# Kernel tuning notes

Hardware: AMD Instinct MI355X
Metric: run time of the kernel (lower is better)

Reference implementation:

```python
"""Two-layer hybrid streaming-encoder trunk with sandwich RMSNorm.

Layer 0 (even): one combined input projection feeds two parallel head groups:
  A) LFM2-style gated short convolution  y = B * conv3(C * h)  (1024 channels, 8 groups of 128)
  B) chunked attention over the own chunk + 8 previous chunks with a clipped
     relative-position bias per head (8 heads x 128)
  Outputs are concatenated and sent through one output projection.
Layer 1 (odd): one combined input projection feeds two parallel head groups:
  C) HGRN2 gated linear recurrence with state expansion and a per-layer lower
     bound on the forget gate (8 heads, expand 128, dv 128), chunkwise form
  D) GLA linear attention with a low-rank data-dependent decay
     (4 heads, dk 128, dv 256), chunkwise form
  Outputs are concatenated and sent through one output projection.
Every layer: h += RMSNorm_post(mixer(RMSNorm_pre(h))); h += RMSNorm_post(MLP(RMSNorm_pre(h)))
with a squared-ReLU MLP of hidden width 4*D_MODEL.

Input x: (BATCH, SEQ, D_MODEL) float32.  Output: (BATCH, SEQ, D_MODEL).
"""
import jax, jax.numpy as jnp
from jax import lax
import numpy as np

D_MODEL = 2048
BATCH = 4
SEQ = 4096
DEPTH = 2

CHUNK = 64
EPS = 1e-6
MIX_HALF = D_MODEL // 2

CONV_WIDTH = 3
CONV_DIM = MIX_HALF
ATT_HEADS = 8
ATT_HEAD_DIM = MIX_HALF // ATT_HEADS
ATT_PAST_CHUNKS = 8
ATT_BAND = (ATT_PAST_CHUNKS + 1) * CHUNK
REL_CLIP = 256
REL_TABLE = (CHUNK - 1) + REL_CLIP + 1

HGRN_HEADS = 8
HGRN_EXPAND = 128
HGRN_DK_TOTAL = HGRN_HEADS * HGRN_EXPAND
HGRN_DV_TOTAL = MIX_HALF
HGRN_DV = HGRN_DV_TOTAL // HGRN_HEADS
GLA_HEADS = 4
GLA_DV_TOTAL = MIX_HALF
GLA_DK_TOTAL = GLA_DV_TOTAL // 2
GLA_DK = GLA_DK_TOTAL // GLA_HEADS
GLA_DV = GLA_DV_TOTAL // GLA_HEADS
GLA_GATE_RANK = 16
GLA_GATE_NORMALIZER = 16.0

EVEN_SIZES = (CONV_DIM, CONV_DIM, CONV_DIM, MIX_HALF, MIX_HALF, MIX_HALF)
ODD_SIZES = (HGRN_DK_TOTAL, HGRN_DK_TOTAL, HGRN_DV_TOTAL, HGRN_DV_TOTAL,
             GLA_DK_TOTAL, GLA_DK_TOTAL, GLA_DV_TOTAL, GLA_DV_TOTAL, GLA_GATE_RANK)
EVEN_IN = 3 * CONV_DIM + 3 * MIX_HALF
ODD_IN = 2 * HGRN_DK_TOTAL + 2 * HGRN_DV_TOTAL + 2 * GLA_DK_TOTAL + 2 * GLA_DV_TOTAL + GLA_GATE_RANK
D_FF = 4 * D_MODEL
N_EVEN = (DEPTH + 1) // 2
N_ODD = DEPTH // 2


def rmsnorm(x, g):
    x32 = x.astype(jnp.float32)
    y = x32 * lax.rsqrt(jnp.mean(x32 * x32, axis=-1, keepdims=True) + EPS)
    return (y * g.astype(jnp.float32)).astype(x.dtype)


def split_cols(t, sizes):
    idx = [int(v) for v in np.cumsum(sizes)[:-1]]
    return jnp.split(t, idx, axis=-1)


def short_conv_mixer(b_gate, c_gate, h, conv_w):
    u = c_gate * h
    s = u.shape[1]
    up = jnp.pad(u, ((0, 0), (CONV_WIDTH - 1, 0), (0, 0)))
    y = conv_w[0] * up[:, 0:s]
    for j in range(1, CONV_WIDTH):
        y = y + conv_w[j] * up[:, j:j + s]
    return b_gate * y


def chunked_band_attention(q, k, v, rel_bias):
    b, s, h, dh = q.shape
    nc = s // CHUNK
    pad = ((0, 0), (ATT_PAST_CHUNKS * CHUNK, 0), (0, 0), (0, 0))
    kp = jnp.pad(k, pad).reshape(b, nc + ATT_PAST_CHUNKS, CHUNK, h, dh)
    vp = jnp.pad(v, pad).reshape(b, nc + ATT_PAST_CHUNKS, CHUNK, h, dh)
    k_band = jnp.concatenate([kp[:, j:j + nc] for j in range(ATT_PAST_CHUNKS + 1)], axis=2)
    v_band = jnp.concatenate([vp[:, j:j + nc] for j in range(ATT_PAST_CHUNKS + 1)], axis=2)
    qc = q.reshape(b, nc, CHUNK, h, dh)
    scores = jnp.einsum('bnqhd,bnkhd->bhnqk', qc, k_band).astype(jnp.float32) * (dh ** -0.5)
    qi = np.arange(CHUNK)[:, None]
    ki = np.arange(ATT_BAND)[None, :]
    rel = ATT_PAST_CHUNKS * CHUNK + qi - ki
    idx = np.clip(rel, -(CHUNK - 1), REL_CLIP) + (CHUNK - 1)
    bias = rel_bias[:, idx].astype(jnp.float32)
    valid = (np.arange(nc)[:, None] + ki // CHUNK) >= ATT_PAST_CHUNKS
    scores = scores + bias[None, :, None]
    scores = jnp.where(valid[None, None, :, None, :], scores, -1e30)
    p = jax.nn.softmax(scores, axis=-1).astype(v.dtype)
    o = jnp.einsum('bhnqk,bnkhd->bnqhd', p, v_band)
    return o.reshape(b, s, h * dh)


def chunk_gated_recurrence(q, k, v, log_a):
    out_dtype = v.dtype
    b, s, h, dk = q.shape
    dv = v.shape[-1]
    nc = s // CHUNK

    def to_chunks(t):
        return t.astype(jnp.float32).reshape(b, nc, CHUNK, h, t.shape[-1]).transpose(1, 0, 3, 2, 4)

    qc, kc, vc = to_chunks(q), to_chunks(k), to_chunks(v)
    bc = jnp.cumsum(to_chunks(log_a), axis=3)
    causal = np.tril(np.ones((CHUNK, CHUNK), dtype=bool))[:, :, None]

    def step(state, inp):
        q_, k_, v_, b_ = inp
        diff = b_[:, :, :, None, :] - b_[:, :, None, :, :]
        decay = jnp.exp(jnp.where(causal, diff, -jnp.inf))
        scores = jnp.einsum('bhtd,bhsd,bhtsd->bhts', q_, k_, decay)
        o = jnp.einsum('bhts,bhse->bhte', scores, v_) + jnp.einsum('bhtd,bhde->bhte', q_ * jnp.exp(b_), state)
        b_last = b_[:, :, -1:, :]
        state = jnp.exp(b_last[:, :, 0, :])[..., None] * state + jnp.einsum('bhsd,bhse->bhde', k_ * jnp.exp(b_last - b_), v_)
        return state, o

    s0 = jnp.zeros((b, h, dk, dv), jnp.float32)
    _, o = lax.scan(step, s0, (qc, kc, vc, bc))
    return o.transpose(1, 0, 3, 2, 4).reshape(b, s, h, dv).astype(out_dtype)


def hgrn2_mixer(q_raw, f_raw, i_raw, g_raw, lb, norm_g):
    b, s, _ = q_raw.shape
    q = jax.nn.silu(q_raw).reshape(b, s, HGRN_HEADS, HGRN_EXPAND)
    f = lb + (1.0 - lb) * jax.nn.sigmoid(f_raw.astype(jnp.float32))
    log_f = jnp.log(f).reshape(b, s, HGRN_HEADS, HGRN_EXPAND)
    k = (1.0 - f).reshape(b, s, HGRN_HEADS, HGRN_EXPAND)
    i = i_raw.reshape(b, s, HGRN_HEADS, HGRN_DV)
    o = chunk_gated_recurrence(q, k, i, log_f)
    o = rmsnorm(o, norm_g.reshape(HGRN_HEADS, HGRN_DV)).reshape(b, s, HGRN_DV_TOTAL)
    return o * jax.nn.silu(g_raw)


def gla_mixer(q_raw, k_raw, v_raw, r_raw, a_lr, wa2, ba, norm_g):
    b, s, _ = q_raw.shape
    q = q_raw.reshape(b, s, GLA_HEADS, GLA_DK) * (GLA_DK ** -0.5)
    k = k_raw.reshape(b, s, GLA_HEADS, GLA_DK)
    v = v_raw.reshape(b, s, GLA_HEADS, GLA_DV)
    log_a = jax.nn.log_sigmoid((a_lr @ wa2 + ba).astype(jnp.float32)) / GLA_GATE_NORMALIZER
    o = chunk_gated_recurrence(q, k, v, log_a.reshape(b, s, GLA_HEADS, GLA_DK))
    o = rmsnorm(o, norm_g.reshape(GLA_HEADS, GLA_DV)).reshape(b, s, GLA_DV_TOTAL)
    return o * jax.nn.silu(r_raw)


def setup_inputs(seed: int = 0) -> dict:
    key = jax.random.key(seed)
    ks = jax.random.split(key, 16)
    f32 = jnp.float32
    nrm = lambda k, shape, sc: jax.random.normal(k, shape, f32) * sc
    return {
        "x": nrm(ks[0], (BATCH, SEQ, D_MODEL), 1.0),
        "norm_g": 1.0 + nrm(ks[1], (DEPTH, 4, D_MODEL), 0.02),
        "even_w_in": nrm(ks[2], (N_EVEN, D_MODEL, EVEN_IN), D_MODEL ** -0.5),
        "even_conv_w": nrm(ks[3], (N_EVEN, CONV_WIDTH, CONV_DIM), CONV_WIDTH ** -0.5),
        "even_rel_bias": nrm(ks[4], (N_EVEN, ATT_HEADS, REL_TABLE), 0.1),
        "even_w_out": nrm(ks[5], (N_EVEN, D_MODEL, D_MODEL), D_MODEL ** -0.5),
        "odd_w_in": nrm(ks[6], (N_ODD, D_MODEL, ODD_IN), D_MODEL ** -0.5),
        "hgrn_lb": nrm(ks[7], (DEPTH, HGRN_DK_TOTAL), 0.5),
        "hgrn_norm_g": 1.0 + nrm(ks[8], (N_ODD, HGRN_DV_TOTAL), 0.02),
        "gla_wa2": nrm(ks[9], (N_ODD, GLA_GATE_RANK, GLA_DK_TOTAL), GLA_GATE_RANK ** -0.5),
        "gla_ba": nrm(ks[10], (N_ODD, GLA_DK_TOTAL), 0.01),
        "gla_norm_g": 1.0 + nrm(ks[11], (N_ODD, GLA_DV_TOTAL), 0.02),
        "odd_w_out": nrm(ks[12], (N_ODD, D_MODEL, D_MODEL), D_MODEL ** -0.5),
        "mlp_w1": nrm(ks[13], (DEPTH, D_MODEL, D_FF), D_MODEL ** -0.5),
        "mlp_w2": nrm(ks[14], (DEPTH, D_FF, D_MODEL), D_FF ** -0.5),
    }


def reference(x, norm_g, even_w_in, even_conv_w, even_rel_bias, even_w_out,
              odd_w_in, hgrn_lb, hgrn_norm_g, gla_wa2, gla_ba, gla_norm_g, odd_w_out,
              mlp_w1, mlp_w2):
    b, s, _ = x.shape
    lb_soft = jax.nn.softmax(hgrn_lb.astype(jnp.float32), axis=0)
    lb_all = jnp.cumsum(lb_soft, axis=0) - lb_soft[0]
    h = x
    for l in range(DEPTH):
        g = norm_g[l]
        u = rmsnorm(h, g[0])
        if l % 2 == 0:
            e = l // 2
            proj = u @ even_w_in[e]
            b_gate, c_gate, hc, q, k, v = split_cols(proj, EVEN_SIZES)
            ya = short_conv_mixer(b_gate, c_gate, hc, even_conv_w[e])
            shp = (b, s, ATT_HEADS, ATT_HEAD_DIM)
            yb = chunked_band_attention(q.reshape(shp), k.reshape(shp), v.reshape(shp), even_rel_bias[e])
            y = jnp.concatenate([ya, yb], axis=-1) @ even_w_out[e]
        else:
            o_i = l // 2
            proj = u @ odd_w_in[o_i]
            hq, hf, hi, hg, gq, gk, gv, gr, ga = split_cols(proj, ODD_SIZES)
            yc = hgrn2_mixer(hq, hf, hi, hg, lb_all[l], hgrn_norm_g[o_i])
            yd = gla_mixer(gq, gk, gv, gr, ga, gla_wa2[o_i], gla_ba[o_i], gla_norm_g[o_i])
            y = jnp.concatenate([yc, yd], axis=-1) @ odd_w_out[o_i]
        h = h + rmsnorm(y, g[1])
        u = rmsnorm(h, g[2])
        z = jnp.square(jax.nn.relu(u @ mlp_w1[l])) @ mlp_w2[l]
        h = h + rmsnorm(z, g[3])
    return h
```

## Files before the change

kernel.hip:

```cpp
#include <hip/hip_runtime.h>
#include <hip/hip_cooperative_groups.h>
#include <cstdio>
namespace cg = cooperative_groups;

#ifndef ONE_LAUNCH
#define ONE_LAUNCH 1
#endif

typedef unsigned short bf16_t;
typedef short bf16x8 __attribute__((ext_vector_type(8)));
typedef float f32x4 __attribute__((ext_vector_type(4)));
typedef unsigned u32x4 __attribute__((ext_vector_type(4)));
typedef unsigned u32x2 __attribute__((ext_vector_type(2)));
#define LAS __attribute__((address_space(3)))

constexpr int DM = 2048, NTOK = 16384, SEQ = 4096, DFF = 8192;
constexpr int LDE = 5120;
constexpr int LDO = 5376;
constexpr float EPS = 1e-6f;

constexpr size_t WS_WOUT = 0;
constexpr size_t WS_W1 = 8388608;
constexpr size_t WS_W2 = WS_W1 + 33554432;
constexpr size_t WS_U = WS_W2 + 33554432;
// ... 269 lines not shown
    for (int row0 = gw; row0 < NTOK; row0 += 2 * NGW) {
        f32x4 h[2][4][2]; u32x4 yw[2][4], hw[2][4];
#pragma unroll
        for (int rr = 0; rr < 2; ++rr) { const size_t rb = (size_t)(row0 + rr * NGW) * DM;
#pragma unroll
            for (int j = 0; j < 4; ++j) { const int col = 512 * j + 8 * lane;
                if (MODE == 0) { h[rr][j][0] = *(const f32x4*)(xin + rb + col); h[rr][j][1] = *(const f32x4*)(xin + rb + col + 4); }
                else { hw[rr][j] = *(const u32x4*)(hb + rb + col); yw[rr][j] = *(const u32x4*)(ysrc + rb + col); } } }
#pragma unroll
        for (int rr = 0; rr < 2; ++rr) {
            const int row = row0 + rr * NGW; const size_t rb = (size_t)row * DM;
            if (MODE != 0) {
                float y[4][8]; float ss = 0.f;
#pragma unroll
                for (int j = 0; j < 4; ++j) {
#pragma unroll
                    for (int e = 0; e < 4; ++e) { y[j][2 * e] = __uint_as_float(yw[rr][j][e] << 16); y[j][2 * e + 1] = __uint_as_float(yw[rr][j][e] & 0xffff0000u);
                        h[rr][j][e >> 1][(2 * e) & 3] = __uint_as_float(hw[rr][j][e] << 16); h[rr][j][e >> 1][(2 * e + 1) & 3] = __uint_as_float(hw[rr][j][e] & 0xffff0000u); }
#pragma unroll
                    for (int e = 0; e < 8; ++e) ss += y[j][e] * y[j][e]; }
                const float rs = rsqrtf(wave_sum(ss) * (1.f / DM) + EPS);
#pragma unroll
                for (int j = 0; j < 4; ++j) { const int col = 512 * j + 8 * lane; const f32x4 ga = *(const f32x4*)(g1 + col), gb = *(const f32x4*)(g1 + col + 4);
#pragma unroll
                    for (int e = 0; e < 4; ++e) { h[rr][j][0][e] += y[j][e] * rs * ga[e]; h[rr][j][1][e] += y[j][4 + e] * rs * gb[e]; }
                    if (MODE == 2) { *(f32x4*)(out + rb + col) = h[rr][j][0]; *(f32x4*)(out + rb + col + 4) = h[rr][j][1]; } }
            }
            if (MODE != 2) {
                float ss = 0.f;
#pragma unroll
                for (int j = 0; j < 4; ++j)
#pragma unroll
                    for (int e = 0; e < 4; ++e) ss += h[rr][j][0][e] * h[rr][j][0][e] + h[rr][j][1][e] * h[rr][j][1][e];
                const float sst = wave_sum(ss);
                if (lane == 0) rsout[row] = sst;
#pragma unroll
                for (int j = 0; j < 4; ++j) { const int col = 512 * j + 8 * lane;
                    u32x4 o; o.x = pk2(h[rr][j][0][0], h[rr][j][0][1]); o.y = pk2(h[rr][j][0][2], h[rr][j][0][3]);
                    o.z = pk2(h[rr][j][1][0], h[rr][j][1][1]); o.w = pk2(h[rr][j][1][2], h[rr][j][1][3]);
                    *(u32x4*)(hb + rb + col) = o; }
            }
        }
    }
}

__device__ __forceinline__ void conv_phase(const bf16_t* __restrict__ P, const float* __restrict__ cw, bf16_t* __restrict__ ycat) {
    const int nthr = gridDim.x * 512;
#pragma unroll 2
    for (int it = blockIdx.x * 512 + threadIdx.x; it < NTOK * 128; it += nthr) {
        const int t = it >> 7, c0 = (it & 127) * 8, tp = t & (SEQ - 1);
        const bf16_t* row = P + (size_t)t * LDE + c0;
        const u32x4 bg = *(const u32x4*)(row), c2 = *(const u32x4*)(row + 1024), h2 = *(const u32x4*)(row + 2048);
        u32x4 c1 = (u32x4){0, 0, 0, 0}, h1 = c1, cz = c1, hz = c1;
        if (tp >= 1) { c1 = *(const u32x4*)(row - LDE + 1024); h1 = *(const u32x4*)(row - LDE + 2048); }
        if (tp >= 2) { cz = *(const u32x4*)(row - 2 * LDE + 1024); hz = *(const u32x4*)(row - 2 * LDE + 2048); }
        float o[8];
#pragma unroll
        for (int e = 0; e < 8; ++e) {
            const int sh = (e & 1) ? 0 : 16; const int w = e >> 1;
            auto get = [&](const u32x4& v) { return __uint_as_float((v[w] << sh) & 0xffff0000u); };
            const float u2 = get(c2) * get(h2), u1 = get(c1) * get(h1), u0 = get(cz) * get(hz);
            const float y = cw[c0 + e] * u0 + cw[1024 + c0 + e] * u1 + cw[2048 + c0 + e] * u2;
            o[e] = get(bg) * y;
        }
        u32x4 w; w.x = pk2(o[0], o[1]); w.y = pk2(o[2], o[3]); w.z = pk2(o[4], o[5]); w.w = pk2(o[6], o[7]);
        *(u32x4*)(ycat + (size_t)t * DM + c0) = w;
    }
}

__device__ __forceinline__ void attn_phase(unsigned char* smem, const bf16_t* __restrict__ P, const bf16_t* __restrict__ VT, const float* __restrict__ relb, bf16_t* __restrict__ ycat) {
    const int tid = threadIdx.x, lane = tid & 63, wave = tid >> 6, half = wave >> 2, w4 = wave & 3, ltid = tid & 255, r = lane & 15, q8 = lane >> 4;
    unsigned char* base = smem + half * 47616;
    bf16_t* kS = (bf16_t*)base;
    bf16_t* vS = (bf16_t*)(base + 17408);
    bf16_t* pS = (bf16_t*)(base + 35840);
    float* bS = (float*)(base + 45056);
    const float scale = 0.08838834764831845f * 1.4426950408889634f;
    for (int pair = blockIdx.x; pair < 1024; pair += gridDim.x) {
        const int hp = pair & 3, n = (pair >> 2) & 63, b = pair >> 8, head = hp * 2 + half;
        const int tok0 = b * SEQ + n * 64;
        __syncthreads();
        for (int i = ltid; i < 640; i += 256) bS[i] = relb[head * 320 + (i < 319 ? i : 319)] * 1.4426950408889634f;
        bf16x8 qf[4];
        { const bf16_t* qp = P + (size_t)(tok0 + 16 * w4 + r) * LDE + 3072 + head * 128 + 8 * q8;
#pragma unroll
          for (int kk = 0; kk < 4; ++kk) qf[kk] = *(const bf16x8*)(qp + 32 * kk); }
        float m[4], l[4]; f32x4 o[8];
#pragma unroll
        for (int j = 0; j < 4; ++j) { m[j] = -1e30f; l[j] = 0.f; }
#pragma unroll
        for (int i = 0; i < 8; ++i) o[i] = (f32x4){0.f, 0.f, 0.f, 0.f};
        const int js0 = (n < 8 ? 8 - n : 0);
        u32x4 kreg[4], vreg[4];
        { const int ktok0 = tok0 + (js0 - 8) * 64;
#pragma unroll
          for (int i = 0; i < 4; ++i) { const int ch = ltid + 256 * i;
              kreg[i] = *(const u32x4*)(P + (size_t)(ktok0 + (ch >> 4)) * LDE + 4096 + head * 128 + (ch & 15) * 8);
              vreg[i] = *(const u32x4*)(VT + (size_t)(head * 128 + (ch >> 3)) * NTOK + ktok0 + (ch & 7) * 8); } }
        for (int js = js0; js <= 8; ++js) {
            __syncthreads();
#pragma unroll
            for (int i = 0; i < 4; ++i) { const int ch = ltid + 256 * i;
                *(u32x4*)(kS + (ch >> 4) * 136 + (ch & 15) * 8) = kreg[i];
                *(u32x4*)(vS + (ch >> 3) * 72 + (ch & 7) * 8) = vreg[i]; }
            __syncthreads();
            if (js < 8) { const int ktok0 = tok0 + (js + 1 - 8) * 64;
#pragma unroll
                for (int i = 0; i < 4; ++i) { const int ch = ltid + 256 * i;
                    kreg[i] = *(const u32x4*)(P + (size_t)(ktok0 + (ch >> 4)) * LDE + 4096 + head * 128 + (ch & 15) * 8);
                    vreg[i] = *(const u32x4*)(VT + (size_t)(head * 128 + (ch >> 3)) * NTOK + ktok0 + (ch & 7) * 8); } }
            f32x4 s[4];
#pragma unroll
            for (int nt = 0; nt < 4; ++nt) { s[nt] = (f32x4){0.f, 0.f, 0.f, 0.f};
#pragma unroll
                for (int kk = 0; kk < 4; ++kk) { const bf16x8 kf = *(const bf16x8*)(kS + (16 * nt + r) * 136 + 32 * kk + 8 * q8);
                    s[nt] = __builtin_amdgcn_mfma_f32_16x16x32_bf16(qf[kk], kf, s[nt], 0, 0, 0); } }
            float alpha[4];
            const float* bT = bS + (16 * w4 + 4 * q8 - r + 63 + (8 - js) * 64);
#pragma unroll
            for (int j = 0; j < 4; ++j) {
                float mx = -1e30f;
#pragma unroll
                for (int nt = 0; nt < 4; ++nt) { const float v = s[nt][j] * scale + bT[j - 16 * nt]; s[nt][j] = v; mx = fmaxf(mx, v); }
                mx = row16_max(mx);
                const float mn = fmaxf(m[j], mx); alpha[j] = __builtin_amdgcn_exp2f(m[j] - mn); m[j] = mn;
                float ps = 0.f;
#pragma unroll
                for (int nt = 0; nt < 4; ++nt) { const float pp = __builtin_amdgcn_exp2f(s[nt][j] - mn); ps += pp; pS[(16 * w4 + 4 * q8 + j) * 72 + 16 * nt + r] = f2bf(pp); }
                l[j] = l[j] * alpha[j] + ps;
            }
#pragma unroll
            for (int i = 0; i < 8; ++i)
#pragma unroll
                for (int j = 0; j < 4; ++j) o[i][j] *= alpha[j];
            LDS_WAIT();
#pragma unroll
            for (int kk = 0; kk < 2; ++kk) { const bf16x8 pf = *(const bf16x8*)(pS + (16 * w4 + r) * 72 + 32 * kk + 8 * q8);
#pragma unroll
                for (int i = 0; i < 8; ++i) { const bf16x8 vf = *(const bf16x8*)(vS + (16 * i + r) * 72 + 32 * kk + 8 * q8);
                    o[i] = __builtin_amdgcn_mfma_f32_16x16x32_bf16(pf, vf, o[i], 0, 0, 0); } }
        }
#pragma unroll
        for (int j = 0; j < 4; ++j) { float lt = l[j];
#pragma unroll
            for (int ofs = 1; ofs < 16; ofs <<= 1) lt += __shfl_xor(lt, ofs);
            const float inv = frcp(lt);
            bf16_t* op = ycat + (size_t)(tok0 + 16 * w4 + 4 * q8 + j) * DM + 1024 + head * 128 + r;
#pragma unroll
            for (int i = 0; i < 8; ++i) op[16 * i] = f2bf(o[i][j] * inv); }
    }
}

template <int KIND, bool WANT_Q>
__device__ __forceinline__ void decay_qk(const Params& p, const bf16_t* __restrict__ P, int tok0, int hd, int d, int tq, float (&bl)[16], float (&kv)[16], float (&qv)[16]) {
    const int col = hd * 128 + d;
    const bf16_t* rp = P + (size_t)(tok0 + 16 * tq) * LDO;
    if (KIND == 0) {
        const float lb = frcp(1.f + __expf(p.hgrn_lb[col] - p.hgrn_lb[1024 + col]));
        float run = 0.f;
#pragma unroll
        for (int jj = 0; jj < 16; ++jj) {
            const float fr = bf2f(rp[(size_t)jj * LDO + 1024 + col]);
            const float f = lb + (1.f - lb) * sigmoidf_(fr);
            run += __logf(f); bl[jj] = run; kv[jj] = 1.f - f;
            if (WANT_Q) { const float qr = bf2f(rp[(size_t)jj * LDO + col]); qv[jj] = qr * sigmoidf_(qr); }
        }
    } else {
        float w[16];
#pragma unroll
        for (int rr = 0; rr < 16; ++rr) w[rr] = p.wa2[rr * 512 + col];
        const float bias = p.ba[col];
        float run = 0.f;
#pragma unroll
        for (int jj = 0; jj < 16; ++jj) {
            const u32x4 g0 = *(const u32x4*)(rp + (size_t)jj * LDO + 5120), g1 = *(const u32x4*)(rp + (size_t)jj * LDO + 5128);
            float xx = bias;
#pragma unroll
            for (int e = 0; e < 4; ++e) {
                xx += __uint_as_float(g0[e] << 16) * w[2 * e] + __uint_as_float(g0[e] & 0xffff0000u) * w[2 * e + 1];
                xx += __uint_as_float(g1[e] << 16) * w[8 + 2 * e] + __uint_as_float(g1[e] & 0xffff0000u) * w[8 + 2 * e + 1];
            }
            const float ls = fminf(xx, 0.f) - __logf(1.f + __expf(-fabsf(xx)));
            run += ls * (1.f / 16.f); bl[jj] = run;
            kv[jj] = bf2f(rp[(size_t)jj * LDO + 3584 + col]);
            if (WANT_Q) qv[jj] = bf2f(rp[(size_t)jj * LDO + 3072 + col]) * 0.08838834764831845f;
        }
    }
}

template <int KIND>
__device__ __forceinline__ void passA_item(const Params& p, unsigned char* smem_base, const bf16_t* __restrict__ P, const bf16_t* __restrict__ VT, bf16_t* __restrict__ ST, float* __restrict__ DEC, int idx, int par) {
    unsigned char* smem = smem_base + par * 57344;
    constexpr int DV = KIND ? 256 : 128;
    const int tid = threadIdx.x, lane = tid & 63, wave = tid >> 6, r = lane & 15, q8 = lane >> 4, d = tid & 127, tq = tid >> 7;
    const int c = idx & 63, bh = idx >> 6, hd = KIND ? (bh & 3) : (bh & 7), b = KIND ? (bh >> 2) : (bh >> 3);
    const int tok0 = b * SEQ + c * 64;
    bf16_t* kT = (bf16_t*)smem;
    bf16_t* vS = (bf16_t*)(smem + 18432);
    float* tot = (float*)(smem + 18432 + 36864);
    float bl[16], kv[16], qv[16];
    u32x4 vr[DV / 64];
    { const bf16_t* vsrc = VT + (size_t)((KIND ? 1024 + hd * 256 : hd * 128)) * NTOK + tok0;
#pragma unroll
      for (int i = 0; i < DV / 64; ++i) { const int ch = tid + 512 * i, row = ch >> 3, c8 = ch & 7; vr[i] = *(const u32x4*)(vsrc + (size_t)row * NTOK + c8 * 8); } }
    decay_qk<KIND, false>(p, P, tok0, hd, d, tq, bl, kv, qv);
    tot[tq * 128 + d] = bl[15];
#pragma unroll
    for (int i = 0; i < DV / 64; ++i) { const int ch = tid + 512 * i, row = ch >> 3, c8 = ch & 7; *(u32x4*)(vS + row * 72 + c8 * 8) = vr[i]; }
    __syncthreads();
    const float t0 = tot[d], t1 = tot[128 + d], t2 = tot[256 + d], t3 = tot[384 + d];
    const float r4 = t0 + t1 + t2 + t3;
    const float rpre = (tq > 0 ? t0 : 0.f) + (tq > 1 ? t1 : 0.f) + (tq > 2 ? t2 : 0.f);
    {
        float kt[16];
#pragma unroll
        for (int jj = 0; jj < 16; ++jj) kt[jj] = kv[jj] * __expf(r4 - rpre - bl[jj]);
        u32x4 w0, w1;
        w0.x = pk2(kt[0], kt[1]); w0.y = pk2(kt[2], kt[3]); w0.z = pk2(kt[4], kt[5]); w0.w = pk2(kt[6], kt[7]);
        w1.x = pk2(kt[8], kt[9]); w1.y = pk2(kt[10], kt[11]); w1.z = pk2(kt[12], kt[13]); w1.w = pk2(kt[14], kt[15]);
        *(u32x4*)(kT + d * 72 + 16 * tq) = w0; *(u32x4*)(kT + d * 72 + 16 * tq + 8) = w1;
    }
    const int gitem = (KIND ? 2048 : 0) + idx;
    if (tq == 0) DEC[(size_t)gitem * 128 + d] = __expf(r4);
    __syncthreads();
    const int d0 = 16 * wave;
    bf16x8 af[2];
#pragma unroll
    for (int kk = 0; kk < 2; ++kk) af[kk] = *(const bf16x8*)(kT + (d0 + r) * 72 + 32 * kk + 8 * q8);
    bf16_t* stb = ST + (KIND ? (size_t)33554432 : 0) + (size_t)idx * (DV * 128);
#pragma unroll
    for (int nt = 0; nt < DV / 16; ++nt) {
        f32x4 acc = (f32x4){0.f, 0.f, 0.f, 0.f};
#pragma unroll
        for (int kk = 0; kk < 2; ++kk) { const bf16x8 bfr = *(const bf16x8*)(vS + (16 * nt + r) * 72 + 32 * kk + 8 * q8);
            acc = __builtin_amdgcn_mfma_f32_16x16x32_bf16(af[kk], bfr, acc, 0, 0, 0); }
        u32x2 w; w.x = pk2(acc[0], acc[1]); w.y = pk2(acc[2], acc[3]);
        *(u32x2*)(stb + (size_t)(16 * nt + r) * 128 + d0 + 4 * q8) = w;
    }
}

__device__ __forceinline__ void scan_phase(bf16_t* __restrict__ ST, const float* __restrict__ DEC) {
    const int nthr = gridDim.x * 512;
    for (int gid = blockIdx.x * 512 + threadIdx.x; gid < 131072; gid += nthr) {
        const int kind = gid >> 16, v = gid & 65535;
        const int vper = kind ? 4096 : 2048, bh = v / vper, vi = v - bh * vper, d0 = (vi * 8) & 127;
        const size_t csz = kind ? 32768 : 16384;
        bf16_t* sp = ST + (kind ? (size_t)33554432 : 0) + (size_t)bh * 64 * csz + (size_t)vi * 8;
        const float* dp = DEC + (size_t)((kind ? 2048 : 0) + bh * 64) * 128 + d0;
        float S[8];
#pragma unroll
        for (int e = 0; e < 8; ++e) S[e] = 0.f;
#pragma unroll 8
        for (int c = 0; c < 64; ++c) {
            const u32x4 u = *(const u32x4*)(sp + (size_t)c * csz);
            const f32x4 da = *(const f32x4*)(dp + c * 128), db = *(const f32x4*)(dp + c * 128 + 4);
            u32x4 w; w.x = pk2(S[0], S[1]); w.y = pk2(S[2], S[3]); w.z = pk2(S[4], S[5]); w.w = pk2(S[6], S[7]);
            *(u32x4*)(sp + (size_t)c * csz) = w;
#pragma unroll
            for (int e = 0; e < 4; ++e) {
                S[2 * e] = S[2 * e] * (e < 2 ? da[2 * e] : db[2 * e - 4]) + __uint_as_float(u[e] << 16);
                S[2 * e + 1] = S[2 * e + 1] * (e < 2 ? da[2 * e + 1] : db[2 * e - 3]) + __uint_as_float(u[e] & 0xffff0000u);
            }
        }
    }
}

template <int KIND>
__device__ __forceinline__ void passC_item(const Params& p, unsigned char* smem, const bf16_t* __restrict__ P, const bf16_t* __restrict__ VT, const bf16_t* __restrict__ ST, bf16_t* __restrict__ ycat, int idx) {
    constexpr int DV = KIND ? 256 : 128;
    const int tid = threadIdx.x, lane = tid & 63, wave = tid >> 6, r = lane & 15, q8 = lane >> 4, d = tid & 127, tq = tid >> 7;
    const int c = idx & 63, bh = idx >> 6, hd = KIND ? (bh & 3) : (bh & 7), b = KIND ? (bh >> 2) : (bh >> 3);
    const int tok0 = b * SEQ + c * 64;
    bf16_t* qs = (bf16_t*)smem;
    bf16_t* qh = (bf16_t*)(smem + 17408);
    bf16_t* ks = (bf16_t*)(smem + 34816);
    bf16_t* vS = (bf16_t*)(smem + 78336);
    bf16_t* pS = (bf16_t*)(smem + 115200);
    float* tot = (float*)(smem + 124416);
    float* ssq = (float*)(smem + 126464);
    float bl[16], kv[16], qv[16];
    u32x4 vr[DV / 64];
    { const bf16_t* vsrc = VT + (size_t)((KIND ? 1024 + hd * 256 : hd * 128)) * NTOK + tok0;
#pragma unroll
      for (int i = 0; i < DV / 64; ++i) { const int ch = tid + 512 * i, row = ch >> 3, c8 = ch & 7; vr[i] = *(const u32x4*)(vsrc + (size_t)row * NTOK + c8 * 8); } }
    decay_qk<KIND, true>(p, P, tok0, hd, d, tq, bl, kv, qv);
    tot[tq * 128 + d] = bl[15];
#pragma unroll
    for (int i = 0; i < DV / 64; ++i) { const int ch = tid + 512 * i, row = ch >> 3, c8 = ch & 7; *(u32x4*)(vS + row * 72 + c8 * 8) = vr[i]; }
    for (int i = tid; i < 64 * 72 / 8; i += 512) *(u32x4*)(pS + i * 8) = (u32x4){0, 0, 0, 0};
    __syncthreads();
    constexpr int NT = DV / 32;
    constexpr int NPRE = 4;
    const int oi = wave & 3, oeh = wave >> 2;
    const bf16_t* stb = ST + (KIND ? (size_t)33554432 : 0) + (size_t)idx * (DV * 128);
    const int gcol = KIND ? 4096 + hd * 256 : 2048 + hd * 128;
    bf16x8 bst[NPRE][4];
#pragma unroll
    for (int nt = 0; nt < NPRE; ++nt)
#pragma unroll
        for (int kk = 0; kk < 4; ++kk) bst[nt][kk] = *(const bf16x8*)(stb + (size_t)(oeh * (DV / 2) + 16 * nt + r) * 128 + 32 * kk + 8 * q8);
    bf16_t graw[4][NT];
#pragma unroll
    for (int j = 0; j < 4; ++j)
#pragma unroll
        for (int nt = 0; nt < NT; ++nt) graw[j][nt] = P[(size_t)(tok0 + 16 * oi + 4 * q8 + j) * LDO + gcol + oeh * (DV / 2) + 16 * nt + r];
    {
        const float t0 = tot[d], t1 = tot[128 + d], t2 = tot[256 + d];
        const float rpre = (tq > 0 ? t0 : 0.f) + (tq > 1 ? t1 : 0.f) + (tq > 2 ? t2 : 0.f);
        const float Ttq = bl[15], rn = rpre + Ttq;
        const float einv = __expf(fminf(-Ttq, 80.f));
        const float f1 = (tq == 1) ? einv : __expf(fminf(t0 - rn, 0.f));
        const float f2 = (tq == 2) ? einv : __expf(fminf(t0 + t1 - rn, 0.f));
        const float f3 = (tq == 3) ? einv : __expf(fminf(t0 + t1 + t2 - rn, 0.f));
        const float erp = __expf(rpre);
#pragma unroll
        for (int jj = 0; jj < 16; ++jj) {
            const int t = 16 * tq + jj;
            const float ql = qv[jj] * __expf(bl[jj]);
            qs[t * 136 + d] = f2bf(ql);
            qh[t * 136 + d] = f2bf(ql * erp);
            const float kb = kv[jj] * __expf(Ttq - bl[jj]);
            if (tq == 0) ks[(0 + t) * 136 + d] = f2bf(kb * einv);
            if (tq <= 1) ks[(16 + t) * 136 + d] = f2bf(kb * f1);
            if (tq <= 2) ks[(48 + t) * 136 + d] = f2bf(kb * f2);
            ks[(96 + t) * 136 + d] = f2bf(kb * f3);
        }
    }
    __syncthreads();
    {
        const int i = wave >> 1, off = 8 * i * (i + 1);
        bf16x8 af[4];
#pragma unroll
        for (int kk = 0; kk < 4; ++kk) af[kk] = *(const bf16x8*)(qs + (16 * i + r) * 136 + 32 * kk + 8 * q8);
        for (int jt = (wave & 1); jt <= i; jt += 2) {
            f32x4 acc = (f32x4){0.f, 0.f, 0.f, 0.f};
#pragma unroll
            for (int kk = 0; kk < 4; ++kk) { const bf16x8 bfr = *(const bf16x8*)(ks + (off + 16 * jt + r) * 136 + 32 * kk + 8 * q8);
                acc = __builtin_amdgcn_mfma_f32_16x16x32_bf16(af[kk], bfr, acc, 0, 0, 0); }
#pragma unroll
            for (int j = 0; j < 4; ++j) { float v = acc[j]; if (jt == i && r > 4 * q8 + j) v = 0.f;
                pS[(16 * i + 4 * q8 + j) * 72 + 16 * jt + r] = f2bf(v); }
        }
    }
    __syncthreads();
    {
        const int i = oi, eh = oeh;
        bf16x8 ap[2], aq[4];
#pragma unroll
        for (int kk = 0; kk < 2; ++kk) ap[kk] = *(const bf16x8*)(pS + (16 * i + r) * 72 + 32 * kk + 8 * q8);
#pragma unroll
        for (int kk = 0; kk < 4; ++kk) aq[kk] = *(const bf16x8*)(qh + (16 * i + r) * 136 + 32 * kk + 8 * q8);
        f32x4 o[NT];
        float ss[4] = {0.f, 0.f, 0.f, 0.f};
#pragma unroll
        for (int nt = 0; nt < NT; ++nt) {
            const int e0 = eh * (DV / 2) + 16 * nt;
            f32x4 acc = (f32x4){0.f, 0.f, 0.f, 0.f};
#pragma unroll
            for (int kk = 0; kk < 2; ++kk) { const bf16x8 bfr = *(const bf16x8*)(vS + (e0 + r) * 72 + 32 * kk + 8 * q8);
                acc = __builtin_amdgcn_mfma_f32_16x16x32_bf16(ap[kk], bfr, acc, 0, 0, 0); }
#pragma unroll
            for (int kk = 0; kk < 4; ++kk) { bf16x8 bfr;
                if (nt < NPRE) bfr = bst[nt < NPRE ? nt : 0][kk]; else bfr = *(const bf16x8*)(stb + (size_t)(e0 + r) * 128 + 32 * kk + 8 * q8);
                acc = __builtin_amdgcn_mfma_f32_16x16x32_bf16(aq[kk], bfr, acc, 0, 0, 0); }
            o[nt] = acc;
#pragma unroll
            for (int j = 0; j < 4; ++j) ss[j] += acc[j] * acc[j];
        }
#pragma unroll
        for (int j = 0; j < 4; ++j) {
#pragma unroll
            for (int ofs = 1; ofs < 16; ofs <<= 1) ss[j] += __shfl_xor(ss[j], ofs);
            if (r == 0) ssq[eh * 64 + 16 * i + 4 * q8 + j] = ss[j];
        }
        __syncthreads();
        const float* ng = (KIND ? p.gla_ng + hd * 256 : p.hgrn_ng + hd * 128);
        const int ycol = KIND ? 1024 + hd * 256 : hd * 128;
#pragma unroll
        for (int j = 0; j < 4; ++j) {
            const int t = 16 * i + 4 * q8 + j;
            const float rstd = __builtin_amdgcn_rsqf((ssq[t] + ssq[64 + t]) * (1.f / DV) + EPS);
            bf16_t* yp = ycat + (size_t)(tok0 + t) * DM + ycol;
#pragma unroll
            for (int nt = 0; nt < NT; ++nt) { const int e = eh * (DV / 2) + 16 * nt + r;
                const float g = bf2f(graw[j][nt]);
                yp[e] = f2bf(o[nt][j] * rstd * ng[e] * (g * sigmoidf_(g))); }
        }
    }
}

#define XB_TMO      128
#define XB_XCNT(j)  (256  + 64 * (j))
#define XB_XSUB(j)  (1280 + 64 * (j))
#define XB_XGEN(j)  (2304 + 64 * (j))
#define XB_TOP      3328
#define XB_TOPGEN   3392
#define XCD_BAR_WORDS 3456
#define XB_SPIN_CAP (1u << 18)
__device__ __forceinline__ unsigned xb_ld(unsigned* p)              { return __hip_atomic_load(p, __ATOMIC_RELAXED, __HIP_MEMORY_SCOPE_AGENT); }
__device__ __forceinline__ unsigned xb_add(unsigned* p, unsigned v) { return __hip_atomic_fetch_add(p, v, __ATOMIC_RELAXED, __HIP_MEMORY_SCOPE_AGENT); }
__device__ __forceinline__ unsigned xb_xcc_id() { return (unsigned)__builtin_amdgcn_s_getreg((3 << 11) | 20) & 0xFu; }
#define XB_SPIN(cond, bar) do { unsigned _sp = 0; while (cond) { __builtin_amdgcn_s_sleep(1); \
    if ((++_sp & 255u) == 0u) { if (xb_ld(&(bar)[XB_TMO])) break; if (_sp > XB_SPIN_CAP) { atomicAdd(&(bar)[XB_TMO], 1u); break; } } } } while (0)
struct XcdBarrier { unsigned* bar; unsigned x; volatile LAS unsigned* st; };
__device__ __forceinline__ XcdBarrier xcd_barrier_post(unsigned* bar, volatile LAS unsigned* st) {
    XcdBarrier b; b.bar = bar; b.x = xb_xcc_id(); b.st = st;
    if (threadIdx.x == 0) (void)xb_add(&bar[XB_XCNT(b.x)], 1u);
    return b;
}
__device__ __forceinline__ void xcd_barrier_complete(unsigned* bar, unsigned x, unsigned& nloc, unsigned& nx) {
    const unsigned G = gridDim.x * gridDim.y * gridDim.z;
    unsigned sum, cnt, mine, sp = 0u;
    for (;;) {
        sum = 0u; cnt = 0u; mine = 0u;
#pragma unroll
        for (unsigned j = 0; j < 16; ++j) { const unsigned c = xb_ld(&bar[XB_XCNT(j)]); sum += c; cnt += (c > 0u) ? 1u : 0u; mine = (j == x) ? c : mine; }
        if (sum == G) break;
        __builtin_amdgcn_s_sleep(1);
        if ((++sp & 255u) == 0u) { if (xb_ld(&bar[XB_TMO])) break; if (sp > XB_SPIN_CAP) { atomicAdd(&bar[XB_TMO], 1u); break; } }
    }
    nloc = mine > 0u ? mine : 1u; nx = cnt > 0u ? cnt : 1u;
}
__device__ __forceinline__ void xcd_barrier(const XcdBarrier& b) {
    asm volatile("s_waitcnt vmcnt(0)" ::: "memory");
    __syncthreads();
    if (threadIdx.x == 0) {
        unsigned* bar = b.bar;
        __builtin_amdgcn_s_waitcnt(0);
        unsigned nloc = b.st[0], nx = b.st[1];
        if (nloc == 0u) { xcd_barrier_complete(bar, b.x, nloc, nx); b.st[0] = nloc; b.st[1] = nx; }
        const unsigned old = xb_add(&bar[XB_XSUB(b.x)], 1u);
        const unsigned gen = old / nloc;
        if (old + 1u == (gen + 1u) * nloc) {
            __builtin_amdgcn_fence(__ATOMIC_RELEASE, "agent");
            asm volatile("s_waitcnt vmcnt(0)" ::: "memory");
            const unsigned og = xb_add(&bar[XB_TOP], 1u);
            const unsigned tg = og / nx;
            if (og + 1u == (tg + 1u) * nx) xb_add(&bar[XB_TOPGEN], 1u);
            else XB_SPIN(xb_ld(&bar[XB_TOPGEN]) == tg, bar);
            __builtin_amdgcn_fence(__ATOMIC_ACQUIRE, "agent");
            xb_add(&bar[XB_XGEN(b.x)], 1u);
            asm volatile("s_waitcnt vmcnt(0)" ::: "memory");
        } else {
            XB_SPIN(xb_ld(&bar[XB_XGEN(b.x)]) == gen, bar);
            __builtin_amdgcn_fence(__ATOMIC_ACQUIRE, "agent");
            asm volatile("s_waitcnt vmcnt(0)" ::: "memory");
        }
    }
    __syncthreads();
}

__global__ void __launch_bounds__(512, 2) fwd_kernel(Params p) {
    extern __shared__ __attribute__((aligned(16))) unsigned char smem[];
    cg::grid_group grid = cg::this_grid();
    const int tid = threadIdx.x, lane = tid & 63, wave = tid >> 6;
    const int G = gridDim.x, gw = blockIdx.x * 8 + wave, NGW = G * 8;
    unsigned char* ws = p.ws;
    bf16_t* Wout = (bf16_t*)(ws + WS_WOUT); bf16_t* W1t = (bf16_t*)(ws + WS_W1); bf16_t* W2t = (bf16_t*)(ws + WS_W2); bf16_t* Win = (bf16_t*)(ws + WS_WIN);
    bf16_t* U = (bf16_t*)(ws + WS_U); bf16_t* BIG = (bf16_t*)(ws + WS_BIG); bf16_t* YZ = (bf16_t*)(ws + WS_YZ);
    bf16_t* VTE = (bf16_t*)(ws + WS_VT_E); bf16_t* VTO = (bf16_t*)(ws + WS_VT_O); bf16_t* ST = (bf16_t*)(ws + WS_ST); float* DEC = (float*)(ws + WS_DEC);
    float* SS = (float*)(ws + WS_SS); unsigned* PCNT = (unsigned*)(ws + WS_PCNT); bf16_t* YC = (bf16_t*)p.out;
    float* SSH0 = SS; float* SSH1 = SS + NTOK; float* SSH2 = SS + 2 * NTOK; float* SSH3 = SS + 3 * NTOK;
    float* scr = (float*)(smem + wave * 8448);
    LAS unsigned char* lds = (LAS unsigned char*)smem;
    const int lo = p.ph_lo, hi = p.ph_hi;
#define IN(k) (lo <= (k) && (k) < hi)
#define SEAM(k) do { if (IN(k) && IN((k) + 1)) xcd_barrier(xbar); } while (0)
    if (lo < 0) grid.sync();
    volatile LAS unsigned* xst = (volatile LAS unsigned*)(lds + 131072 + 1024);
    if (tid < 4) xst[tid] = 0u;
    __syncthreads();
    XcdBarrier xbar; xbar.bar = (unsigned*)(ws + WS_BAR); xbar.x = 0; xbar.st = xst;
    if (hi - lo > 1) xbar = xcd_barrier_post((unsigned*)(ws + WS_BAR), xst);

    if (IN(0)) {
        cvt_seg(p.even_w_in, DM, 6144, 0, 5120, Win, 0, p.norm_g, scr, gw, NGW, lane);
        cvt_seg(p.even_w_in, DM, 6144, 5120, 1024, Win, 5120, p.norm_g, scr, gw, NGW, lane);
        cvt_seg(p.even_w_out, DM, DM, 0, DM, Wout, 0, nullptr, scr, gw, NGW, lane);
        cvt_seg(p.w1, DM, DFF, 0, DFF, W1t, 0, p.norm_g + 2 * DM, scr, gw, NGW, lane);
        cvt_seg(p.w2, DFF, DM, 0, DM, W2t, 0, nullptr, scr, gw, NGW, lane);
        rowwise<0>(p.x, nullptr, nullptr, U, SSH0, nullptr, gw, NGW, lane);
    }
    SEAM(0);
    if (IN(1)) {
        { pg8::Gemm g{U, Win, NTOK, LDE, DM}; pg8::StaticOrder S; S.init(NTOK, LDE, G, blockIdx.x); pg8::EpiB<0, 1> E{BIG, LDE, SSH0}; pg8::gemm_phase(lds, g, S, E); }
        { pg8::Gemm g{Win + (size_t)5120 * DM, U, 1024, NTOK, DM}; pg8::StaticOrder S; S.init(1024, NTOK, G, blockIdx.x); pg8::EpiB<0, 2> E{VTE, NTOK, SSH0}; pg8::gemm_phase(lds, g, S, E); }
    }
    SEAM(1);
    if (IN(2)) { conv_phase(BIG, p.conv_w, YC); attn_phase(smem, BIG, VTE, p.rel_bias, YC); }
    SEAM(2);
    if (IN(3)) { pg8::Gemm g{YC, Wout, NTOK, DM, DM}; pg8::PanelOrder S{(int)blockIdx.x}; pg8::EpiRes<false> E{U, nullptr, p.norm_g + 1 * DM, SS + 4 * NTOK, SSH1, PCNT}; pg8::gemm_phase(lds, g, S, E); }
    SEAM(3);
    if (IN(5)) { pg8::Gemm g{U, W1t, NTOK, DFF, DM}; pg8::StaticOrder S; S.init(NTOK, DFF, G, blockIdx.x); pg8::EpiB<1, 1> E{BIG, DFF, SSH1}; pg8::gemm_phase(lds, g, S, E); }
    SEAM(5);
    if (IN(6)) { pg8::Gemm g{BIG, W2t, NTOK, DM, DFF}; pg8::PanelOrder S{(int)blockIdx.x}; pg8::EpiRes<false> E{U, nullptr, p.norm_g + 3 * DM, SS + 5 * NTOK, SSH2, PCNT + 64}; pg8::gemm_phase(lds, g, S, E); }
    SEAM(6);
    if (IN(7)) {
        const float* wi = p.odd_w_in;
        cvt_seg(wi, DM, 7184, 0, 2048, Win, 0, p.norm_g + 4 * DM, scr, gw, NGW, lane);
        cvt_seg(wi, DM, 7184, 3072, 2048, Win, 2048, p.norm_g + 4 * DM, scr, gw, NGW, lane);
        cvt_seg(wi, DM, 7184, 6144, 1040, Win, 4096, p.norm_g + 4 * DM, scr, gw, NGW, lane);
        cvt_seg(wi, DM, 7184, 2048, 1024, Win, 5376, p.norm_g + 4 * DM, scr, gw, NGW, lane);
        cvt_seg(wi, DM, 7184, 5120, 1024, Win, 6400, p.norm_g + 4 * DM, scr, gw, NGW, lane);
        cvt_seg(p.odd_w_out, DM, DM, 0, DM, Wout, 0, nullptr, scr, gw, NGW, lane);
        cvt_seg(p.w1 + (size_t)DM * DFF, DM, DFF, 0, DFF, W1t, 0, p.norm_g + 6 * DM, scr, gw, NGW, lane);
        cvt_seg(p.w2 + (size_t)DM * DFF, DFF, DM, 0, DM, W2t, 0, nullptr, scr, gw, NGW, lane);
    }
    SEAM(7);
    if (IN(8)) {
        { pg8::Gemm g{U, Win, NTOK, 5120, DM}; pg8::StaticOrder S; S.init(NTOK, 5120, G, blockIdx.x); pg8::EpiB<0, 1> E{BIG, LDO, SSH2}; pg8::gemm_phase(lds, g, S, E); }
        { pg8::Gemm g{Win + (size_t)5376 * DM, U, 2048, NTOK, DM}; pg8::StaticOrder S; S.init(2048, NTOK, G, blockIdx.x); pg8::EpiB<0, 2> E{VTO, NTOK, SSH2}; pg8::gemm_phase(lds, g, S, E); }
        if (wave < 4) {
            const int r = lane & 15, q8 = lane >> 4, t0 = (blockIdx.x * 4 + wave) * 16;
            if (t0 < NTOK) {
                const bf16_t* ap = U + (size_t)(t0 + r) * DM + 8 * q8;
                const bf16_t* bp = Win + (size_t)(5120 + r) * DM + 8 * q8;
                f32x4 acc = (f32x4){0.f, 0.f, 0.f, 0.f};
#pragma unroll 8
                for (int kk = 0; kk < DM / 32; ++kk) { const bf16x8 a = *(const bf16x8*)(ap + 32 * kk), b = *(const bf16x8*)(bp + 32 * kk);
                    acc = __builtin_amdgcn_mfma_f32_16x16x32_bf16(a, b, acc, 0, 0, 0); }
#pragma unroll
                for (int j = 0; j < 4; ++j) BIG[(size_t)(t0 + 4 * q8 + j) * LDO + 5120 + r] = f2bf(acc[j] * __builtin_amdgcn_rsqf(SSH2[t0 + 4 * q8 + j] * (1.f / DM) + EPS));
            }
        }
    }
    SEAM(8);
    if (IN(9)) {
        int par = 0;
        for (int it = blockIdx.x; it < 2048; it += G) { passA_item<0>(p, smem, BIG, VTO, ST, DEC, it, par); par ^= 1; }
        for (int it = blockIdx.x; it < 1024; it += G) { passA_item<1>(p, smem, BIG, VTO, ST, DEC, it, par); par ^= 1; }
    }
    SEAM(9);
    if (IN(10)) scan_phase(ST, DEC);
    SEAM(10);
    if (IN(11)) {
        for (int it = blockIdx.x; it < 2048; it += G) passC_item<0>(p, smem, BIG, VTO, ST, YC, it);
        for (int it = blockIdx.x; it < 1024; it += G) passC_item<1>(p, smem, BIG, VTO, ST, YC, it);
    }
    SEAM(11);
    if (IN(12)) { pg8::Gemm g{YC, Wout, NTOK, DM, DM}; pg8::PanelOrder S{(int)blockIdx.x}; pg8::EpiRes<false> E{U, nullptr, p.norm_g + 5 * DM, SS + 6 * NTOK, SSH3, PCNT + 128}; pg8::gemm_phase(lds, g, S, E); }
    SEAM(12);
    if (IN(14)) { pg8::Gemm g{U, W1t, NTOK, DFF, DM}; pg8::StaticOrder S; S.init(NTOK, DFF, G, blockIdx.x); pg8::EpiB<1, 1> E{BIG, DFF, SSH3}; pg8::gemm_phase(lds, g, S, E); }
    SEAM(14);
    if (IN(15)) { pg8::Gemm g{BIG, W2t, NTOK, DM, DFF}; pg8::PanelOrder S{(int)blockIdx.x}; pg8::EpiRes<true> E{U, p.out, p.norm_g + 7 * DM, SS + 7 * NTOK, nullptr, PCNT + 192}; pg8::gemm_phase(lds, g, S, E); }
#undef IN
#undef SEAM
}

constexpr int NPHASE = 17;

extern "C" void kernel_launch(void* const* d_in, const int* in_sizes, int n_in, void* d_out, int out_size, void* d_ws, size_t ws_size, hipStream_t stream) {
    static int grid = 0;
    if (grid == 0) {
        if (ws_size < WS_END) fprintf(stderr, "kernel_launch: workspace too small: %zu < %zu\n", ws_size, (size_t)WS_END);
        int dev = 0, cus = 0, per_cu = 0;
        hipGetDevice(&dev);
        hipDeviceGetAttribute(&cus, hipDeviceAttributeMultiprocessorCount, dev);
        if (hipFuncSetAttribute((const void*)fwd_kernel, hipFuncAttributeMaxDynamicSharedMemorySize, LDS_BYTES) != hipSuccess) fprintf(stderr, "kernel_launch: hipFuncSetAttribute failed\n");
        if (hipOccupancyMaxActiveBlocksPerMultiprocessor(&per_cu, (const void*)fwd_kernel, 512, LDS_BYTES) != hipSuccess || per_cu < 1) { per_cu = 1; (void)hipGetLastError(); }
        grid = cus * (per_cu > 1 ? 1 : per_cu);
        if (grid <= 0) grid = 256;
    }
    Params p{};
    p.x = (const float*)d_in[0]; p.norm_g = (const float*)d_in[1]; p.even_w_in = (const float*)d_in[2]; p.conv_w = (const float*)d_in[3];
    p.rel_bias = (const float*)d_in[4]; p.even_w_out = (const float*)d_in[5]; p.odd_w_in = (const float*)d_in[6]; p.hgrn_lb = (const float*)d_in[7];
    p.hgrn_ng = (const float*)d_in[8]; p.wa2 = (const float*)d_in[9]; p.ba = (const float*)d_in[10]; p.gla_ng = (const float*)d_in[11];
    p.odd_w_out = (const float*)d_in[12]; p.w1 = (const float*)d_in[13]; p.w2 = (const float*)d_in[14];
    p.out = (float*)d_out; p.ws = (unsigned char*)d_ws;
#if ONE_LAUNCH
    (void)hipMemsetAsync((unsigned char*)d_ws + WS_BAR, 0, WS_ZERO_BYTES, stream);
    p.ph_lo = 0; p.ph_hi = NPHASE;
    void* args[] = {&p};
    hipError_t e = hipLaunchCooperativeKernel((const void*)fwd_kernel, dim3(grid), dim3(512), args, LDS_BYTES, stream);
    if (e != hipSuccess) fprintf(stderr, "cooperative launch failed: %s (grid %d)\n", hipGetErrorString(e), grid);
#else
    for (int k = 0; k < NPHASE; ++k) {
        p.ph_lo = k; p.ph_hi = k + 1;
        hipLaunchKernelGGL(fwd_kernel, dim3(grid), dim3(512), LDS_BYTES, stream, p);
    }
#endif
}
```

Measured before the change: 3.430 ms.

## Prefetch next work item's raw gate and V data in chunkwise passes

Moves the per-item global loads (forget/key gate columns, query columns and V tiles) of the chunkwise linear-attention passes into a separate load_raw step. Each item now issues the loads for the next item into registers right after its first barrier, so they overlap with the current item's MFMA work. This hides global-memory latency at the start of each persistent-loop iteration, but raises register pressure (about 32 extra bf16 values plus V vectors live across the item), which could lower occupancy or cause spills.

```diff
diff --git a/kernel.hip b/kernel.hip
--- a/kernel.hip
+++ b/kernel.hip
@@ -445,7 +445,7 @@
 }
 
 template <int KIND, bool WANT_Q>
-__device__ __forceinline__ void decay_qk(const Params& p, const bf16_t* __restrict__ P, int tok0, int hd, int d, int tq, float (&bl)[16], float (&kv)[16], float (&qv)[16]) {
+__device__ __forceinline__ void decay_qk(const Params& p, const bf16_t* __restrict__ P, int tok0, int hd, int d, int tq, float (&bl)[16], float (&kv)[16], float (&qv)[16], const bf16_t (&ra)[16], const bf16_t (&rq)[16]) {
     const int col = hd * 128 + d;
     const bf16_t* rp = P + (size_t)(tok0 + 16 * tq) * LDO;
     if (KIND == 0) {
@@ -453,10 +453,10 @@
         float run = 0.f;
 #pragma unroll
         for (int jj = 0; jj < 16; ++jj) {
-            const float fr = bf2f(rp[(size_t)jj * LDO + 1024 + col]);
+            const float fr = bf2f(ra[jj]);
             const float f = lb + (1.f - lb) * sigmoidf_(fr);
             run += __logf(f); bl[jj] = run; kv[jj] = 1.f - f;
-            if (WANT_Q) { const float qr = bf2f(rp[(size_t)jj * LDO + col]); qv[jj] = qr * sigmoidf_(qr); }
+            if (WANT_Q) { const float qr = bf2f(rq[jj]); qv[jj] = qr * sigmoidf_(qr); }
         }
     } else {
         float w[16];
@@ -475,14 +475,28 @@
             }
             const float ls = fminf(xx, 0.f) - __logf(1.f + __expf(-fabsf(xx)));
             run += ls * (1.f / 16.f); bl[jj] = run;
-            kv[jj] = bf2f(rp[(size_t)jj * LDO + 3584 + col]);
-            if (WANT_Q) qv[jj] = bf2f(rp[(size_t)jj * LDO + 3072 + col]) * 0.08838834764831845f;
-        }
-    }
+            kv[jj] = bf2f(ra[jj]);
+            if (WANT_Q) qv[jj] = bf2f(rq[jj]) * 0.08838834764831845f;
+        }
+    }
+}
+
+template <int KIND, bool WANT_Q>
+__device__ __forceinline__ void load_raw(const bf16_t* __restrict__ P, const bf16_t* __restrict__ VT, int idx, bf16_t (&ra)[16], bf16_t (&rq)[16], u32x4 (&vr)[KIND ? 4 : 2]) {
+    constexpr int DV = KIND ? 256 : 128;
+    const int tid = threadIdx.x, d = tid & 127, tq = tid >> 7;
+    const int c = idx & 63, bh = idx >> 6, hd = KIND ? (bh & 3) : (bh & 7), b = KIND ? (bh >> 2) : (bh >> 3);
+    const int tok0 = b * SEQ + c * 64, col = hd * 128 + d;
+    const bf16_t* rp = P + (size_t)(tok0 + 16 * tq) * LDO;
+#pragma unroll
+    for (int jj = 0; jj < 16; ++jj) { ra[jj] = rp[(size_t)jj * LDO + (KIND ? 3584 : 1024) + col]; if (WANT_Q) rq[jj] = rp[(size_t)jj * LDO + (KIND ? 3072 : 0) + col]; }
+    const bf16_t* vsrc = VT + (size_t)((KIND ? 1024 + hd * 256 : hd * 128)) * NTOK + tok0;
+#pragma unroll
+    for (int i = 0; i < DV / 64; ++i) { const int ch = tid + 512 * i, row = ch >> 3, c8 = ch & 7; vr[i] = *(const u32x4*)(vsrc + (size_t)row * NTOK + c8 * 8); }
 }
 
 template <int KIND>
-__device__ __forceinline__ void passA_item(const Params& p, unsigned char* smem_base, const bf16_t* __restrict__ P, const bf16_t* __restrict__ VT, bf16_t* __restrict__ ST, float* __restrict__ DEC, int idx, int par) {
+__device__ __forceinline__ void passA_item(const Params& p, unsigned char* smem_base, const bf16_t* __restrict__ P, const bf16_t* __restrict__ VT, bf16_t* __restrict__ ST, float* __restrict__ DEC, int idx, int par, int nidx, bf16_t (&ra)[16], bf16_t (&rq)[16], u32x4 (&vr)[KIND ? 4 : 2]) {
     unsigned char* smem = smem_base + par * 57344;
     constexpr int DV = KIND ? 256 : 128;
     const int tid = threadIdx.x, lane = tid & 63, wave = tid >> 6, r = lane & 15, q8 = lane >> 4, d = tid & 127, tq = tid >> 7;
@@ -492,15 +506,12 @@
     bf16_t* vS = (bf16_t*)(smem + 18432);
     float* tot = (float*)(smem + 18432 + 36864);
     float bl[16], kv[16], qv[16];
-    u32x4 vr[DV / 64];
-    { const bf16_t* vsrc = VT + (size_t)((KIND ? 1024 + hd * 256 : hd * 128)) * NTOK + tok0;
-#pragma unroll
-      for (int i = 0; i < DV / 64; ++i) { const int ch = tid + 512 * i, row = ch >> 3, c8 = ch & 7; vr[i] = *(const u32x4*)(vsrc + (size_t)row * NTOK + c8 * 8); } }
-    decay_qk<KIND, false>(p, P, tok0, hd, d, tq, bl, kv, qv);
+    decay_qk<KIND, false>(p, P, tok0, hd, d, tq, bl, kv, qv, ra, rq);
     tot[tq * 128 + d] = bl[15];
 #pragma unroll
     for (int i = 0; i < DV / 64; ++i) { const int ch = tid + 512 * i, row = ch >> 3, c8 = ch & 7; *(u32x4*)(vS + row * 72 + c8 * 8) = vr[i]; }
     __syncthreads();
+    if (nidx >= 0) load_raw<KIND, false>(P, VT, nidx, ra, rq, vr);
     const float t0 = tot[d], t1 = tot[128 + d], t2 = tot[256 + d], t3 = tot[384 + d];
     const float r4 = t0 + t1 + t2 + t3;
     const float rpre = (tq > 0 ? t0 : 0.f) + (tq > 1 ? t1 : 0.f) + (tq > 2 ? t2 : 0.f);
@@ -559,7 +570,7 @@
 }
 
 template <int KIND>
-__device__ __forceinline__ void passC_item(const Params& p, unsigned char* smem, const bf16_t* __restrict__ P, const bf16_t* __restrict__ VT, const bf16_t* __restrict__ ST, bf16_t* __restrict__ ycat, int idx) {
+__device__ __forceinline__ void passC_item(const Params& p, unsigned char* smem, const bf16_t* __restrict__ P, const bf16_t* __restrict__ VT, const bf16_t* __restrict__ ST, bf16_t* __restrict__ ycat, int idx, int nidx, bf16_t (&ra)[16], bf16_t (&rq)[16], u32x4 (&vr)[KIND ? 4 : 2]) {
     constexpr int DV = KIND ? 256 : 128;
     const int tid = threadIdx.x, lane = tid & 63, wave = tid >> 6, r = lane & 15, q8 = lane >> 4, d = tid & 127, tq = tid >> 7;
     const int c = idx & 63, bh = idx >> 6, hd = KIND ? (bh & 3) : (bh & 7), b = KIND ? (bh >> 2) : (bh >> 3);
@@ -572,16 +583,13 @@
     float* tot = (float*)(smem + 124416);
     float* ssq = (float*)(smem + 126464);
     float bl[16], kv[16], qv[16];
-    u32x4 vr[DV / 64];
-    { const bf16_t* vsrc = VT + (size_t)((KIND ? 1024 + hd * 256 : hd * 128)) * NTOK + tok0;
-#pragma unroll
-      for (int i = 0; i < DV / 64; ++i) { const int ch = tid + 512 * i, row = ch >> 3, c8 = ch & 7; vr[i] = *(const u32x4*)(vsrc + (size_t)row * NTOK + c8 * 8); } }
-    decay_qk<KIND, true>(p, P, tok0, hd, d, tq, bl, kv, qv);
+    decay_qk<KIND, true>(p, P, tok0, hd, d, tq, bl, kv, qv, ra, rq);
     tot[tq * 128 + d] = bl[15];
 #pragma unroll
     for (int i = 0; i < DV / 64; ++i) { const int ch = tid + 512 * i, row = ch >> 3, c8 = ch & 7; *(u32x4*)(vS + row * 72 + c8 * 8) = vr[i]; }
     for (int i = tid; i < 64 * 72 / 8; i += 512) *(u32x4*)(pS + i * 8) = (u32x4){0, 0, 0, 0};
     __syncthreads();
+    if (nidx >= 0) load_raw<KIND, true>(P, VT, nidx, ra, rq, vr);
     constexpr int NT = DV / 32;
     constexpr int NPRE = 4;
     const int oi = wave & 3, oeh = wave >> 2;
@@ -820,15 +828,19 @@
     SEAM(8);
     if (IN(9)) {
         int par = 0;
-        for (int it = blockIdx.x; it < 2048; it += G) { passA_item<0>(p, smem, BIG, VTO, ST, DEC, it, par); par ^= 1; }
-        for (int it = blockIdx.x; it < 1024; it += G) { passA_item<1>(p, smem, BIG, VTO, ST, DEC, it, par); par ^= 1; }
+        { bf16_t ra[16], rq[16]; u32x4 vr[2]; load_raw<0, false>(BIG, VTO, blockIdx.x, ra, rq, vr);
+          for (int it = blockIdx.x; it < 2048; it += G) { passA_item<0>(p, smem, BIG, VTO, ST, DEC, it, par, (it + G < 2048) ? it + G : -1, ra, rq, vr); par ^= 1; } }
+        { bf16_t ra[16], rq[16]; u32x4 vr[4]; load_raw<1, false>(BIG, VTO, blockIdx.x, ra, rq, vr);
+          for (int it = blockIdx.x; it < 1024; it += G) { passA_item<1>(p, smem, BIG, VTO, ST, DEC, it, par, (it + G < 1024) ? it + G : -1, ra, rq, vr); par ^= 1; } }
     }
     SEAM(9);
     if (IN(10)) scan_phase(ST, DEC);
     SEAM(10);
     if (IN(11)) {
-        for (int it = blockIdx.x; it < 2048; it += G) passC_item<0>(p, smem, BIG, VTO, ST, YC, it);
-        for (int it = blockIdx.x; it < 1024; it += G) passC_item<1>(p, smem, BIG, VTO, ST, YC, it);
+        { bf16_t ra[16], rq[16]; u32x4 vr[2]; load_raw<0, true>(BIG, VTO, blockIdx.x, ra, rq, vr);
+          for (int it = blockIdx.x; it < 2048; it += G) passC_item<0>(p, smem, BIG, VTO, ST, YC, it, (it + G < 2048) ? it + G : -1, ra, rq, vr); }
+        { bf16_t ra[16], rq[16]; u32x4 vr[4]; load_raw<1, true>(BIG, VTO, blockIdx.x, ra, rq, vr);
+          for (int it = blockIdx.x; it < 1024; it += G) passC_item<1>(p, smem, BIG, VTO, ST, YC, it, (it + G < 1024) ? it + G : -1, ra, rq, vr); }
     }
     SEAM(11);
     if (IN(12)) { pg8::Gemm g{YC, Wout, NTOK, DM, DM}; pg8::PanelOrder S{(int)blockIdx.x}; pg8::EpiRes<false> E{U, nullptr, p.norm_g + 5 * DM, SS + 6 * NTOK, SSH3, PCNT + 128}; pg8::gemm_phase(lds, g, S, E); }
```

After: 3.362 ms. 2.0% less time.
